# Optimization experiments

Measured on AMD Instinct MI355X. Metric: run time of the kernel, lower is better.

Reference implementation:

```python
import math
import jax, jax.numpy as jnp
from jax import lax

D_MODEL = 1024
BATCH = 8
SEQ = 8192
DEPTH = 2

CTX_LEN = 256
GRID_W = 64
QBLOCK = 128
WINDOW = 128
ROPE_THETA = 10000.0
EPS = 1e-6
NEG_INF = -1e30
D_FF = 2816
N_SUBLAYERS = 3
N_BRANCH = 4

HEAD_DIM = 64
GQA_HEADS = 4
GQA_KV_HEADS = 2
MLA_HEADS = 4
MLA_Q_RANK = 256
MLA_KV_RANK = 128
MLA_NOPE = 64
MLA_ROPE = 32
MLA_V = 64
DIFF_HEADS = 4
DIFF_QK = 32
DIFF_V = 2 * DIFF_QK
SWA_HEADS = 4
SWA_KV_HEADS = 2
BRANCH_W = 256

GQA_COLS = (GQA_HEADS + 2 * GQA_KV_HEADS) * HEAD_DIM
MLA_COLS = MLA_Q_RANK + MLA_KV_RANK + MLA_ROPE
DIFF_COLS = DIFF_HEADS * (4 * DIFF_QK + DIFF_V)
SWA_COLS = (SWA_HEADS + 2 * SWA_KV_HEADS) * HEAD_DIM
GATE_COLS = N_BRANCH * D_MODEL
IN_SPLITS = [GQA_COLS, GQA_COLS + MLA_COLS, GQA_COLS + MLA_COLS + DIFF_COLS,
             GQA_COLS + MLA_COLS + DIFF_COLS + SWA_COLS]
IN_COLS = IN_SPLITS[-1] + GATE_COLS

GQA_SCALE = HEAD_DIM ** -0.5
MLA_SCALE = (MLA_NOPE + MLA_ROPE) ** -0.5
DIFF_SCALE = DIFF_QK ** -0.5


def rms_norm(x, g):
    xf = x.astype(jnp.float32)
    y = xf * lax.rsqrt(jnp.mean(xf * xf, axis=-1, keepdims=True) + EPS)
    return (y * g.astype(jnp.float32)).astype(x.dtype)


def adaln(x, g, shift, scale):
    return rms_norm(x, g) * (1 + scale[:, None, :]) + shift[:, None, :]


def swiglu(x, w_gate, w_up, w_down):
    return (jax.nn.silu(x @ w_gate) * (x @ w_up)) @ w_down


def ffn_half(x, mod_s, g_pre, g_post, w_gate, w_up, w_down):
    u = adaln(x, g_pre, mod_s[:, 0], mod_s[:, 1])
    return x + 0.5 * mod_s[:, 2][:, None, :] * rms_norm(swiglu(u, w_gate, w_up, w_down), g_post)


def axial_rope_tables(n_tokens, rot_dim):
    rows = n_tokens // GRID_W
    row = jnp.repeat(jnp.arange(rows, dtype=jnp.float32), GRID_W)
    col = jnp.tile(jnp.arange(GRID_W, dtype=jnp.float32), rows)
    half = rot_dim // 2
    inv_freq = ROPE_THETA ** (-jnp.arange(0, half, 2, dtype=jnp.float32) / half)
    ang_r = row[:, None] * inv_freq[None, :]
    ang_c = col[:, None] * inv_freq[None, :]
    return (jnp.cos(ang_r), jnp.sin(ang_r), jnp.cos(ang_c), jnp.sin(ang_c))


def _rotate(x, cos, sin):
    n = x.shape[-1] // 2
    x1, x2 = x[..., :n], x[..., n:]
    cos, sin = cos[:, None, :], sin[:, None, :]
    return jnp.concatenate([x1 * cos - x2 * sin, x2 * cos + x1 * sin], axis=-1)


def apply_axial_rope(x, rope):
    if rope is None:
        return x
    cos_r, sin_r, cos_c, sin_c = rope
    h = x.shape[-1] // 2
    out = jnp.concatenate([_rotate(x[..., :h], cos_r, sin_r), _rotate(x[..., h:], cos_c, sin_c)], axis=-1)
    return out.astype(x.dtype)


def q_heads(q, n_kv):
    B, T, H, d = q.shape
    return q.reshape(B, T, n_kv, H // n_kv, d).transpose(0, 2, 3, 1, 4)


def kv_heads(k):
    return k.transpose(0, 2, 1, 3)


def merge_heads(o):
    B, K, G, T, d = o.shape
    return o.transpose(0, 3, 1, 2, 4).reshape(B, T, K * G * d)


def gqa_proj(h, n_heads, n_kv, rope, q_gain=None, k_gain=None):
    B, T, _ = h.shape
    q, k, v = jnp.split(h, [n_heads * HEAD_DIM, (n_heads + n_kv) * HEAD_DIM], axis=-1)
    q = q.reshape(B, T, n_heads, HEAD_DIM)
    k = k.reshape(B, T, n_kv, HEAD_DIM)
    v = v.reshape(B, T, n_kv, HEAD_DIM)
    if q_gain is not None:
        q = rms_norm(q, q_gain)
        k = rms_norm(k, k_gain)
    q = apply_axial_rope(q, rope)
    k = apply_axial_rope(k, rope)
    return q_heads(q, n_kv), kv_heads(k), kv_heads(v)


def mla_proj(h, q_gain, kv_gain, w_uq, w_ukv, rope):
    B, T, _ = h.shape
    c_q, c_kv, k_pe = jnp.split(h, [MLA_Q_RANK, MLA_Q_RANK + MLA_KV_RANK], axis=-1)
    q = (rms_norm(c_q, q_gain) @ w_uq).reshape(B, T, MLA_HEADS, MLA_NOPE + MLA_ROPE)
    kv = (rms_norm(c_kv, kv_gain) @ w_ukv).reshape(B, T, MLA_HEADS, MLA_NOPE + MLA_V)
    q_nope, q_pe = q[..., :MLA_NOPE], q[..., MLA_NOPE:]
    k_nope, v = kv[..., :MLA_NOPE], kv[..., MLA_NOPE:]
    q_pe = apply_axial_rope(q_pe, rope)
    k_pe = apply_axial_rope(k_pe[:, :, None, :], rope)
    q = jnp.concatenate([q_nope, q_pe], axis=-1)
    k = jnp.concatenate([k_nope, jnp.broadcast_to(k_pe, (B, T, MLA_HEADS, MLA_ROPE))], axis=-1)
    return q_heads(q, MLA_HEADS), kv_heads(k), kv_heads(v)


def diff_proj(h, rope):
    B, T, _ = h.shape
    q, k, v = jnp.split(h, [2 * DIFF_HEADS * DIFF_QK, 4 * DIFF_HEADS * DIFF_QK], axis=-1)
    q = apply_axial_rope(q.reshape(B, T, 2 * DIFF_HEADS, DIFF_QK), rope).reshape(B, T, DIFF_HEADS, 2, DIFF_QK)
    k = apply_axial_rope(k.reshape(B, T, 2 * DIFF_HEADS, DIFF_QK), rope).reshape(B, T, DIFF_HEADS, 2, DIFF_QK)
    v = v.reshape(B, T, DIFF_HEADS, DIFF_V)
    return (q_heads(q[..., 0, :], DIFF_HEADS), q_heads(q[..., 1, :], DIFF_HEADS),
            kv_heads(k[..., 0, :]), kv_heads(k[..., 1, :]), kv_heads(v))


def sweep_query_blocks(block_fn, *qs):
    S = qs[0].shape[-2]
    nb = S // QBLOCK

    def split(a):
        return jnp.moveaxis(a.reshape(a.shape[:-2] + (nb, QBLOCK, a.shape[-1])), -3, 0)

    out = lax.map(lambda xs: block_fn(xs[0], *xs[1]), (jnp.arange(nb), tuple(split(a) for a in qs)))
    out = jnp.moveaxis(out, 0, -3)
    return out.reshape(out.shape[:-3] + (S, out.shape[-1]))


def _scores(q, k, scale):
    return jnp.einsum('bkgqd,bktd->bkgqt', q, k, preferred_element_type=jnp.float32) * scale


def _weigh(p, v):
    return jnp.einsum('bkgqt,bktd->bkgqd', p.astype(v.dtype), v)


def _sink_column(sink, s):
    return jnp.broadcast_to(sink.astype(jnp.float32)[None, :, :, None, None], s.shape[:-1] + (1,))


def dense_attention(q, k, v, scale, sink=None):
    def block(b, qb):
        s = _scores(qb, k, scale)
        if sink is None:
            return _weigh(jax.nn.softmax(s, axis=-1), v)
        p = jax.nn.softmax(jnp.concatenate([s, _sink_column(sink, s)], axis=-1), axis=-1)[..., :-1]
        return _weigh(p, v)
    return sweep_query_blocks(block, q)


def diff_attention(q1, q2, k1, k2, v, lam, scale):
    def block(b, q1b, q2b):
        p = (jax.nn.softmax(_scores(q1b, k1, scale), axis=-1)
             - lam * jax.nn.softmax(_scores(q2b, k2, scale), axis=-1))
        return _weigh(p, v)
    return sweep_query_blocks(block, q1, q2)


def window_attention(q, k, v, k_ctx, v_ctx, sink, scale):
    S = q.shape[-2]
    pad = ((0, 0), (0, 0), (QBLOCK, QBLOCK), (0, 0))
    k_pad, v_pad = jnp.pad(k, pad), jnp.pad(v, pad)
    qi = jnp.arange(QBLOCK)[:, None]
    kj = jnp.arange(3 * QBLOCK)[None, :]
    band = jnp.abs(kj - qi - QBLOCK) <= WINDOW

    def block(b, qb):
        kb = lax.dynamic_slice_in_dim(k_pad, b * QBLOCK, 3 * QBLOCK, axis=2)
        vb = lax.dynamic_slice_in_dim(v_pad, b * QBLOCK, 3 * QBLOCK, axis=2)
        j = (b - 1) * QBLOCK + kj
        allowed = band & (j >= 0) & (j < S)
        s_lat = jnp.where(allowed, _scores(qb, kb, scale), NEG_INF)
        s_ctx = _scores(qb, k_ctx, scale)
        s = jnp.concatenate([s_ctx, s_lat, _sink_column(sink, s_lat)], axis=-1)
        p = jax.nn.softmax(s, axis=-1)[..., :-1]
        return _weigh(p, jnp.concatenate([v_ctx, vb], axis=2))
    return sweep_query_blocks(block, q)


def diff_finish(o, gain, lam_init):
    return merge_heads(rms_norm(o, gain) * (1 - lam_init))


def diff_lambda_init(layer):
    return 0.8 - 0.6 * math.exp(-0.3 * layer)


def merge_branches(h_gate, outs, w_branch, w_out):
    g = jax.nn.sigmoid(h_gate.reshape(h_gate.shape[:-1] + (N_BRANCH, D_MODEL)))
    y = g[..., 0, :] * (outs[0] @ w_branch[0])
    for i in range(1, N_BRANCH):
        y = y + g[..., i, :] * (outs[i] @ w_branch[i])
    return y @ w_out


def token_mixers(u, u_c, w_in, gqa_q_norm, gqa_k_norm, mla_q_norm, mla_kv_norm, mla_w_uq, mla_w_ukv,
                 diff_lambda, diff_subln, swa_sink, w_branch, w_out, lam_init, ropes, need_ctx):
    h = jnp.split(u @ w_in, IN_SPLITS, axis=-1)
    hc = jnp.split(u_c @ w_in, IN_SPLITS, axis=-1)
    sink = swa_sink.reshape(SWA_KV_HEADS, SWA_HEADS // SWA_KV_HEADS)
    lf = diff_lambda.astype(jnp.float32)
    lam = jnp.exp(jnp.sum(lf[0] * lf[1])) - jnp.exp(jnp.sum(lf[2] * lf[3])) + lam_init

    def cat(a_ctx, a_lat):
        return jnp.concatenate([a_ctx, a_lat], axis=2)

    qa, ka, va = gqa_proj(h[0], GQA_HEADS, GQA_KV_HEADS, ropes[HEAD_DIM], gqa_q_norm, gqa_k_norm)
    qa_c, ka_c, va_c = gqa_proj(hc[0], GQA_HEADS, GQA_KV_HEADS, None, gqa_q_norm, gqa_k_norm)
    qm, km, vm = mla_proj(h[1], mla_q_norm, mla_kv_norm, mla_w_uq, mla_w_ukv, ropes[MLA_ROPE])
    qm_c, km_c, vm_c = mla_proj(hc[1], mla_q_norm, mla_kv_norm, mla_w_uq, mla_w_ukv, None)
    q1, q2, k1, k2, vd = diff_proj(h[2], ropes[DIFF_QK])
    q1_c, q2_c, k1_c, k2_c, vd_c = diff_proj(hc[2], None)
    qs, ks, vs = gqa_proj(h[3], SWA_HEADS, SWA_KV_HEADS, ropes[HEAD_DIM])
    qs_c, ks_c, vs_c = gqa_proj(hc[3], SWA_HEADS, SWA_KV_HEADS, None)

    outs = [merge_heads(dense_attention(qa, cat(ka_c, ka), cat(va_c, va), GQA_SCALE)),
            merge_heads(dense_attention(qm, cat(km_c, km), cat(vm_c, vm), MLA_SCALE)),
            diff_finish(diff_attention(q1, q2, cat(k1_c, k1), cat(k2_c, k2), cat(vd_c, vd), lam, DIFF_SCALE),
                        diff_subln, lam_init),
            merge_heads(window_attention(qs, ks, vs, ks_c, vs_c, sink, GQA_SCALE))]
    y = merge_branches(h[4], outs, w_branch, w_out)
    if not need_ctx:
        return y, None
    outs_c = [merge_heads(dense_attention(qa_c, ka_c, va_c, GQA_SCALE)),
              merge_heads(dense_attention(qm_c, km_c, vm_c, MLA_SCALE)),
              diff_finish(diff_attention(q1_c, q2_c, k1_c, k2_c, vd_c, lam, DIFF_SCALE), diff_subln, lam_init),
              merge_heads(dense_attention(qs_c, ks_c, vs_c, GQA_SCALE, sink))]
    return y, merge_branches(hc[4], outs_c, w_branch, w_out)

# ... rest of the reference not shown
```

## Files before the change

kernel.hip:

```cpp
#include <hip/hip_runtime.h>
#include <hip/hip_cooperative_groups.h>
#include <cstdio>
#include <cstdint>
namespace cg = cooperative_groups;

#define LAS __attribute__((address_space(3)))
typedef unsigned short bf16_t;
typedef short bf16x8 __attribute__((ext_vector_type(8)));
typedef short s16x4 __attribute__((ext_vector_type(4)));
typedef float f32x4 __attribute__((ext_vector_type(4)));
typedef float f32x16 __attribute__((ext_vector_type(16)));
typedef unsigned u32x4 __attribute__((ext_vector_type(4)));
typedef unsigned u32x2 __attribute__((ext_vector_type(2)));

constexpr int DM = 1024, NB = 8, SEQ = 8192, CTX = 256, RPB = SEQ + CTX, R = NB * RPB, DFF = 2816;
constexpr int NHIN = 2304, INCOLS = 6304, GATE0 = 2208;
constexpr int MODW = 9216;
constexpr float EPS = 1e-6f;
constexpr float LOG2E = 1.4426950408889634f;
constexpr float QS_GQA = 0.125f * LOG2E, QS_MLA = 0.10206207261596577f * LOG2E, QS_DIFF = 0.17677669529663687f * LOG2E;

constexpr size_t MiB = 1u << 20;
constexpr size_t WS_MOD = 0;
constexpr size_t WS_XC = 2 * MiB;
// ... 85 lines not shown
                    for (int n = 0; n < 2; ++n)
#pragma unroll
                        for (int e = 0; e < 4; ++e) { const float g = acc[ai][0][m][n][e], up = acc[ai][1][m][n][e]; h[n * 4 + e] = g * sigmoidf_(g) * up; }
                    u32x4 w; w.x = cvt_pk_bf16(h[0], h[1]); w.y = cvt_pk_bf16(h[2], h[3]); w.z = cvt_pk_bf16(h[4], h[5]); w.w = cvt_pk_bf16(h[6], h[7]);
                    *(u32x4*)rowp = w; }
        } else if (mode == 3) {
            const int col0 = u.pn * BM + wc * 32 + 8 * fq;
#pragma unroll
            for (int ai = 0; ai < 2; ++ai)
#pragma unroll
                for (int m = 0; m < 4; ++m) { bf16_t* rowp = O + (size_t)(row0 + ai * HALF + m * 16) * ldc + col0;
#pragma unroll
                    for (int bj = 0; bj < 2; ++bj) { const f32x4 v0 = acc[ai][bj][m][0], v1 = acc[ai][bj][m][1];
                        u32x4 w; w.x = cvt_pk_bf16(sigmoidf_(v0[0]), sigmoidf_(v0[1])); w.y = cvt_pk_bf16(sigmoidf_(v0[2]), sigmoidf_(v0[3]));
                        w.z = cvt_pk_bf16(sigmoidf_(v1[0]), sigmoidf_(v1[1])); w.w = cvt_pk_bf16(sigmoidf_(v1[2]), sigmoidf_(v1[3]));
                        *(u32x4*)(rowp + bj * HALF) = w; } }
        } else {
            const int gcol0 = u.pn * BM + wc * 32 + 8 * fq, col0 = u.pn * 64 + wc * 16 + 4 * fq;
#pragma unroll
            for (int ai = 0; ai < 2; ++ai)
#pragma unroll
                for (int m = 0; m < 4; ++m) { float y0 = 0.f, y1 = 0.f, y2 = 0.f, y3 = 0.f;
                    const bf16_t* gp = (const bf16_t*)scr + (size_t)(row0 + ai * HALF + m * 16) * 4096 + gcol0;
#pragma unroll
                    for (int bj = 0; bj < 2; ++bj) { const u32x4 w = *(const u32x4*)(gp + bj * HALF); const f32x4 v0 = acc[ai][bj][m][0], v1 = acc[ai][bj][m][1];
                        y0 += bflo(w.x) * v0[0] + bflo(w.z) * v1[0]; y1 += bfhi(w.x) * v0[1] + bfhi(w.z) * v1[1];
                        y2 += bflo(w.y) * v0[2] + bflo(w.w) * v1[2]; y3 += bfhi(w.y) * v0[3] + bfhi(w.w) * v1[3]; }
                    u32x2 o; o.x = cvt_pk_bf16(y0, y1); o.y = cvt_pk_bf16(y2, y3);
                    *(u32x2*)(O + (size_t)(row0 + ai * HALF + m * 16) * ldc + col0) = o; }
        }
    }
};

template <class Sched>
__device__ __forceinline__ void gemm_phase(LAS unsigned char* lds, const Gemm g, const Sched& S, const Epi& E) {
    const int tid = ptid(), wid = __builtin_amdgcn_readfirstlane(tid >> 6), lane = tid & 63, wr = wid >> 2, wc = wid & 3, fr = lane & 15, fq = lane >> 4;
    const int K = g.K, nt = K / BK;
    unsigned voffA[2], voffB[2];
#pragma unroll
    for (int i = 0; i < 2; ++i) { int Rr, C; stage_rc(tid * 16 + i * 8192, Rr, C); const int Rb = (Rr & ~31) + perm32(Rr & 31);
        voffA[i] = (unsigned)(Rr * g.lda + C) * 2u; voffB[i] = (unsigned)(Rb * g.ldb + C) * 2u; }
    const size_t kstep = (size_t)(BK * 2);
    const size_t hsA = (size_t)HALF * g.lda * 2, hsB = (size_t)HALF * g.ldb * 2;
    const size_t tsA = 2 * hsA, tsB = 2 * hsB;
    const unsigned ldsw = (unsigned)wid * 1024u;
    const int aoff = lds_byte(wr * 64 + fr, fq * 8), boff = lds_byte(wc * 32 + fr, fq * 8);
#define PG8_SA(b, h) (((b) * 2 + (h)) * HTB)
#define PG8_SB(b, h) ((4 + (b) * 2 + (h)) * HTB)
#define PG8_STAGE(bufoff, gbase, voff) do { _Pragma("unroll") for (int _i = 0; _i < 2; ++_i) \
        __builtin_amdgcn_global_load_lds((const unsigned*)((const char*)(gbase) + (voff)[_i]), (LAS unsigned*)(lds + (bufoff) + ldsw + _i * 8192), 16, 0, 0); } while (0)
#define PG8_LDA(dst, b, h) do { _Pragma("unroll") for (int m = 0; m < 4; ++m) _Pragma("unroll") for (int k = 0; k < 2; ++k) dst[m][k] = *(const LAS bf16x8*)(lds + PG8_SA(b, h) + aoff + m * 2048 + k * 1024); } while (0)
#define PG8_LDB(dst, b, h) do { _Pragma("unroll") for (int n = 0; n < 2; ++n) _Pragma("unroll") for (int k = 0; k < 2; ++k) dst[n][k] = *(const LAS bf16x8*)(lds + PG8_SB(b, h) + boff + n * 2048 + k * 1024); } while (0)
#define PG8_MMA(ai, bj, At, Bt) do { __builtin_amdgcn_s_setprio(1); _Pragma("unroll") for (int m = 0; m < 4; ++m) _Pragma("unroll") for (int n = 0; n < 2; ++n) _Pragma("unroll") for (int k = 0; k < 2; ++k) \
        acc[ai][bj][m][n] = __builtin_amdgcn_mfma_f32_16x16x32_bf16(Bt[n][k], At[m][k], acc[ai][bj][m][n], 0, 0, 0); __builtin_amdgcn_s_setprio(0); } while (0)
#define PG8_WAIT_V(n) asm volatile("s_waitcnt vmcnt(" #n ")" ::: "memory")
#define PG8_WAIT_L(n) asm volatile("s_waitcnt lgkmcnt(" #n ")" ::: "memory")
#define PG8_BAR __builtin_amdgcn_s_barrier()
#define PG8_SCHED __builtin_amdgcn_sched_barrier(0)
#define PG8_UA(u) ((const char*)((u).kind ? g.A2 : g.A) + (size_t)(u).pm * tsA)
#define PG8_UB(u) ((const char*)((u).kind ? g.Bt2 : g.Bt) + (size_t)(u).pn * tsB)
    Unit cur, nxt; int ui = 0;
    if (!S.next(0, cur)) return;
    f32x4 acc[2][2][4][2];
#pragma unroll
    for (int a = 0; a < 2; ++a)
#pragma unroll
        for (int b = 0; b < 2; ++b)
#pragma unroll
            for (int m = 0; m < 4; ++m)
#pragma unroll
                for (int n = 0; n < 2; ++n) acc[a][b][m][n] = (f32x4){0.f, 0.f, 0.f, 0.f};
    bf16x8 At[4][2], B0[2][2], B1[2][2];
    const char* cA = PG8_UA(cur); const char* cB = PG8_UB(cur);
    {
        PG8_STAGE(PG8_SB(0, 0), cB, voffB); PG8_STAGE(PG8_SB(0, 1), cB + hsB, voffB); PG8_STAGE(PG8_SA(0, 0), cA, voffA); PG8_STAGE(PG8_SA(0, 1), cA + hsA, voffA);
        if (wr == 1) PG8_BAR;
        PG8_WAIT_V(2); PG8_BAR;
        PG8_STAGE(PG8_SB(1, 0), cB + kstep, voffB); PG8_STAGE(PG8_SA(1, 0), cA + kstep, voffA); PG8_STAGE(PG8_SB(1, 1), cB + hsB + kstep, voffB);
        PG8_WAIT_V(6); PG8_BAR;
    }
    for (;;) {
        const bool has_next = S.next(ui + 1, nxt);
        const char* nA = has_next ? PG8_UA(nxt) : cA; const char* nB = has_next ? PG8_UB(nxt) : cB;
        for (int t = 0; t < nt; t += 2) {
            const bool last = (t == nt - 2);
            const char* a1 = cA + (size_t)(t + 1) * kstep;
            const char* a2 = last ? nA : cA + (size_t)(t + 2) * kstep; const char* b2 = last ? nB : cB + (size_t)(t + 2) * kstep;
            const char* a3 = a2 + kstep; const char* b3 = b2 + kstep;
            PG8_LDB(B0, 0, 0); PG8_LDB(B1, 0, 1); PG8_SCHED; PG8_LDA(At, 0, 0); PG8_STAGE(PG8_SA(1, 1), a1 + hsA, voffA);
            PG8_WAIT_V(8); PG8_WAIT_L(0); PG8_BAR; PG8_MMA(0, 0, At, B0); PG8_MMA(0, 1, At, B1); PG8_BAR; PG8_SCHED;
            PG8_LDA(At, 0, 1); PG8_STAGE(PG8_SB(0, 0), b2, voffB); PG8_STAGE(PG8_SB(0, 1), b2 + hsB, voffB); PG8_STAGE(PG8_SA(0, 0), a2, voffA);
            PG8_WAIT_V(8); PG8_WAIT_L(0); PG8_BAR; PG8_MMA(1, 0, At, B0); PG8_MMA(1, 1, At, B1); PG8_BAR; PG8_SCHED;
            PG8_LDB(B0, 1, 0); PG8_LDB(B1, 1, 1); PG8_SCHED; PG8_LDA(At, 1, 0); PG8_STAGE(PG8_SA(0, 1), a2 + hsA, voffA);
            PG8_WAIT_V(8); PG8_WAIT_L(0); PG8_BAR; PG8_MMA(0, 0, At, B0); PG8_MMA(0, 1, At, B1); PG8_BAR; PG8_SCHED;
            PG8_LDA(At, 1, 1); PG8_STAGE(PG8_SB(1, 0), b3, voffB); PG8_STAGE(PG8_SB(1, 1), b3 + hsB, voffB); PG8_STAGE(PG8_SA(1, 0), a3, voffA);
            PG8_WAIT_V(8); PG8_WAIT_L(0); PG8_BAR; PG8_MMA(1, 0, At, B0); PG8_MMA(1, 1, At, B1); PG8_BAR; PG8_SCHED;
        }
        if (wr == 0) PG8_BAR;
        E(acc, cur, wr, wc, fr, fq);
        if (!has_next) break;
#pragma unroll
        for (int a = 0; a < 2; ++a)
#pragma unroll
            for (int b = 0; b < 2; ++b)
#pragma unroll
                for (int m = 0; m < 4; ++m)
#pragma unroll
                    for (int n = 0; n < 2; ++n) acc[a][b][m][n] = (f32x4){0.f, 0.f, 0.f, 0.f};
        cur = nxt; cA = nA; cB = nB; ++ui;
        if (wr == 1) PG8_BAR;
    }
    PG8_WAIT_V(0);
    PG8_BAR;
#undef PG8_SA
#undef PG8_SB
#undef PG8_STAGE
#undef PG8_LDA
#undef PG8_LDB
#undef PG8_MMA
#undef PG8_WAIT_V
#undef PG8_WAIT_L
#undef PG8_BAR
#undef PG8_SCHED
#undef PG8_UA
#undef PG8_UB
}
}

struct Args {
    const float* x; const float* c; const float* ctx; const float* c_ctx; const float* w_mod; const float* b_mod; const float* g_pre; const float* g_post;
    const float* w_gate; const float* w_up; const float* w_down; const float* w_in; const float* gqa_qn; const float* gqa_kn; const float* mla_qn; const float* mla_kvn;
    const float* w_uq; const float* w_ukv; const float* dlam; const float* dsub; const float* sink; const float* w_branch; const float* w_out;
    float* out; unsigned char* ws; int ph_lo, ph_hi;
};
typedef const __attribute__((address_space(4))) Args CArgs;

template <class F>
__device__ __forceinline__ void conv_item(bf16_t* WT, int K, int nblk, int item, LAS float* scr, int lane, const F& f) {
    const int kb = item / nblk, nb = item % nblk, k0 = 64 * kb, n0 = 32 * nb;
#pragma unroll 8
    for (int i = 0; i < 32; ++i) { const int kk = 2 * i + (lane >> 5); scr[kk * 33 + (lane & 31)] = f(n0 + (lane & 31), k0 + kk); }
    asm volatile("s_waitcnt lgkmcnt(0)" ::: "memory");
    const int c = lane & 7;
#pragma unroll
    for (int j = 0; j < 4; ++j) { const int n = (lane >> 3) + 8 * j; const LAS float* s = scr + (8 * c) * 33 + n;
        u32x4 o; o.x = pk2(s[0 * 33], s[1 * 33]); o.y = pk2(s[2 * 33], s[3 * 33]); o.z = pk2(s[4 * 33], s[5 * 33]); o.w = pk2(s[6 * 33], s[7 * 33]);
        *(u32x4*)(WT + (size_t)(n0 + n) * K + k0 + 8 * c) = o; }
    asm volatile("s_waitcnt lgkmcnt(0)" ::: "memory");
}

__device__ __forceinline__ void p0_phase(CArgs& a, LAS unsigned char* lds) {
    const int tid = ptid(), lane = tid & 63, wave = tid >> 6;
// ... 166 lines not shown
#pragma unroll
            for (int c = 0; c < 4; ++c) vst[(384 + c * 64 + lane) * (VSTR / 2)] = h[1440 + c * 64 + lane];
#pragma unroll
            for (int c = 0; c < 6; ++c) { float v = bf2f(h[1696 + c * 64 + lane]); v = rope64(v, lane, lat, tab, prow, pcol); if (c < 4) v *= QS_GQA; h[1696 + c * 64 + lane] = (bf16_t)f2bf(v); }
#pragma unroll
            for (int c = 0; c < 2; ++c) vst[(640 + c * 64 + lane) * (VSTR / 2)] = h[2080 + c * 64 + lane];
        }
        __syncthreads();
        bf16_t* vt = VT + (size_t)b * 768 * RPB + t0;
        for (int p = tid; p < 768 * 8; p += 512) { const int vr = p >> 3, seg = p & 7;
            const LAS u32x2* s = (const LAS u32x2*)(lds + vr * VSTR + seg * 16); const u32x2 lo = s[0], hi = s[1];
            *(u32x4*)(vt + (size_t)vr * RPB + seg * 8) = (u32x4){lo.x, lo.y, hi.x, hi.y}; }
        __syncthreads();
    }
}

__device__ __forceinline__ int crow(int r, int hi) { return (r & 3) + 8 * (r >> 2) + 4 * hi; }
constexpr int AT_KBUF = 64 * (96 * 2 + 16);
constexpr int AT_VSTR = 144, AT_VBUF = 64 * AT_VSTR;
constexpr int AT_K0 = 0, AT_V0 = 2 * AT_KBUF, AT_WS = AT_V0 + 2 * AT_VBUF;

struct AttnSrc { const bf16_t* Q; int ldq; const bf16_t* K1; int ldk1; const bf16_t* K2; int ldk2; const bf16_t* VT; };

template <int DQK, bool WIN>
__device__ __forceinline__ void attn_pass(const AttnSrc& s, int NT, int lo, int q0lat, float sink_l2, bool has_sink, LAS unsigned char* lds, f32x16 (&o)[2]) {
    constexpr int KSTR = DQK * 2 + 16, NCH = DQK / 8, NKS = DQK / 16;
    const int tid = ptid(), lane = tid & 63, r32 = lane & 31, hi = lane >> 5; const int wid = __builtin_amdgcn_readfirstlane(tid >> 6);
    LAS float* wsf = (LAS float*)(lds + AT_WS) + wid * 32;
    bf16x8 qf[NKS];
    { const bf16_t* qp = s.Q + (size_t)(wid * 32 + r32) * s.ldq + 8 * hi;
#pragma unroll
        for (int ks = 0; ks < NKS; ++ks) qf[ks] = *(const bf16x8*)(qp + 16 * ks); }
    o[0] = (f32x16){}; o[1] = (f32x16){};
    float mhat = -1e30f, lsum = 0.f;
    const int kkey0 = tid / NCH, kc0 = tid % NCH;
    const int kkey1 = (tid + 512) / NCH, kc1 = (tid + 512) % NCH;
    const bool kv0 = tid < 64 * NCH, kv1 = (DQK == 96) && (tid < 256);
    const int vdv = tid >> 3, vseg = tid & 7;
    u32x4 kr0, kr1, vr;
    auto kaddr = [&](int key, int c) -> const bf16_t* { return (DQK == 96 && c >= 8) ? s.K2 + (size_t)key * s.ldk2 + (c - 8) * 8 : s.K1 + (size_t)key * s.ldk1 + c * 8; };
#define AT_TILE(i) ((i) < 4 ? (i) : lo - 4 + (i))
#define AT_GLOAD(i) do { const int key0_ = AT_TILE(i) * 64; \
        if (kv0) kr0 = *(const u32x4*)kaddr(key0_ + kkey0, kc0); if (kv1) kr1 = *(const u32x4*)kaddr(key0_ + kkey1, kc1); \
        vr = *(const u32x4*)(s.VT + (size_t)vdv * RPB + key0_ + vseg * 8); } while (0)
#define AT_LSTORE(buf) do { if (kv0) *(LAS u32x4*)(lds + AT_K0 + (buf) * AT_KBUF + kkey0 * KSTR + kc0 * 16) = kr0; \
        if (kv1) *(LAS u32x4*)(lds + AT_K0 + (buf) * AT_KBUF + kkey1 * KSTR + kc1 * 16) = kr1; \
        *(LAS u32x4*)(lds + AT_V0 + (buf) * AT_VBUF + vdv * AT_VSTR + vseg * 16) = vr; } while (0)
    AT_GLOAD(0); AT_LSTORE(0);
    __syncthreads();
    for (int i = 0; i < NT; ++i) {
        const int buf = i & 1;
        if (i + 1 < NT) AT_GLOAD(i + 1);
        const LAS unsigned char* kb = lds + AT_K0 + buf * AT_KBUF + r32 * KSTR + hi * 16;
        f32x16 s0 = (f32x16){}, s1 = (f32x16){};
#pragma unroll
        for (int ks = 0; ks < NKS; ++ks) {
            const bf16x8 a0 = *(const LAS bf16x8*)(kb + ks * 32), a1 = *(const LAS bf16x8*)(kb + 32 * KSTR + ks * 32);
            s0 = __builtin_amdgcn_mfma_f32_32x32x16_bf16(a0, qf[ks], s0, 0, 0, 0);
            s1 = __builtin_amdgcn_mfma_f32_32x32x16_bf16(a1, qf[ks], s1, 0, 0, 0);
        }
        if (WIN && i >= 4) {
            const int jb = AT_TILE(i) * 64 - CTX + 4 * hi, qi = q0lat + wid * 32 + r32;
#pragma unroll
            for (int r = 0; r < 16; ++r) { const int j = jb + (r & 3) + 8 * (r >> 2); const int d0 = qi - j, d1 = qi - (j + 32);
                if (d0 > 128 || d0 < -128) s0[r] = -1e30f; if (d1 > 128 || d1 < -128) s1[r] = -1e30f; }
        }
        float rm = s0[0];
#pragma unroll
        for (int r = 1; r < 16; ++r) rm = fmaxf(rm, s0[r]);
#pragma unroll
        for (int r = 0; r < 16; ++r) rm = fmaxf(rm, s1[r]);
        rm = fmaxf(rm, __shfl_xor(rm, 32));
        if (__any(rm > mhat + 8.f)) {
            const float nm = fmaxf(mhat, rm), f = fexp2(mhat - nm);
            lsum *= f; mhat = nm;
            if (hi == 0) wsf[r32] = f;
#pragma unroll
            for (int r = 0; r < 16; ++r) { const float fr_ = wsf[crow(r, hi)]; o[0][r] *= fr_; o[1][r] *= fr_; }
        }
        float ps = 0.f;
#pragma unroll
        for (int r = 0; r < 16; ++r) { s0[r] = fexp2(s0[r] - mhat); s1[r] = fexp2(s1[r] - mhat); ps += s0[r] + s1[r]; }
        lsum += ps;
        bf16x8 pa[4];
#pragma unroll
        for (int kk = 0; kk < 4; ++kk) {
            u32x4 w;
            if (kk < 2) { w.x = pk2(s0[8 * kk + 0], s0[8 * kk + 1]); w.y = pk2(s0[8 * kk + 2], s0[8 * kk + 3]); w.z = pk2(s0[8 * kk + 4], s0[8 * kk + 5]); w.w = pk2(s0[8 * kk + 6], s0[8 * kk + 7]); }
            else { const int k2 = kk - 2; w.x = pk2(s1[8 * k2 + 0], s1[8 * k2 + 1]); w.y = pk2(s1[8 * k2 + 2], s1[8 * k2 + 3]); w.z = pk2(s1[8 * k2 + 4], s1[8 * k2 + 5]); w.w = pk2(s1[8 * k2 + 6], s1[8 * k2 + 7]); }
            pa[kk] = __builtin_bit_cast(bf16x8, w);
        }
        const LAS unsigned char* vb = lds + AT_V0 + buf * AT_VBUF + r32 * AT_VSTR + hi * 8;
#pragma unroll
        for (int dvb = 0; dvb < 2; ++dvb)
#pragma unroll
            for (int kk = 0; kk < 4; ++kk) {
                const u32x2 lo_ = *(const LAS u32x2*)(vb + dvb * 32 * AT_VSTR + kk * 32), hi_ = *(const LAS u32x2*)(vb + dvb * 32 * AT_VSTR + kk * 32 + 16);
                const bf16x8 bv = __builtin_bit_cast(bf16x8, (u32x4){lo_.x, lo_.y, hi_.x, hi_.y});
                o[dvb] = __builtin_amdgcn_mfma_f32_32x32x16_bf16(pa[kk], bv, o[dvb], 0, 0, 0);
            }
        if (i + 1 < NT) AT_LSTORE(buf ^ 1);
        __syncthreads();
    }
    float lt = lsum + __shfl_xor(lsum, 32);
    if (has_sink) lt += fexp2(sink_l2 - mhat);
    if (hi == 0) wsf[r32] = frcp(lt);
#pragma unroll
    for (int r = 0; r < 16; ++r) { const float fr_ = wsf[crow(r, hi)]; o[0][r] *= fr_; o[1][r] *= fr_; }
#undef AT_TILE
#undef AT_GLOAD
#undef AT_LSTORE
}

__device__ __forceinline__ void attn_store(bf16_t* O, int row0, int col0, const f32x16 (&o)[2]) {
    const int tid_ = ptid(); const int lane = tid_ & 63, r32 = lane & 31, hi = lane >> 5, wid = tid_ >> 6;
#pragma unroll
    for (int dvb = 0; dvb < 2; ++dvb)
#pragma unroll
        for (int r = 0; r < 16; ++r) O[(size_t)(row0 + wid * 32 + crow(r, hi)) * 1024 + col0 + dvb * 32 + r32] = (bf16_t)f2bf(o[dvb][r]);
}

__device__ __forceinline__ void attn_unit(CArgs& a, int l, int branch, int b, int h, int qb, float lam, float lam_init, LAS unsigned char* lds) {
    const bf16_t* HIN = (const bf16_t*)(a.ws + WS_BIG) + (size_t)b * RPB * NHIN; const bf16_t* MUP = (const bf16_t*)(a.ws + WS_Y) + (size_t)b * RPB * 1024;
    const bf16_t* VT = (const bf16_t*)(a.ws + WS_VT) + (size_t)b * 768 * RPB; bf16_t* OUTS = (bf16_t*)(a.ws + WS_OUTS);
    const bool cq = qb < 0; const int qrow = cq ? 0 : CTX + 256 * qb;
    const int NTd = cq ? 4 : 132;
    const int orow0 = b * RPB + qrow;
    f32x16 o[2];
    AttnSrc s;
    if (branch == 0) {
        s.Q = HIN + (size_t)qrow * NHIN + 64 * h; s.ldq = NHIN; s.K1 = HIN + 256 + 64 * (h >> 1); s.ldk1 = NHIN; s.K2 = nullptr; s.ldk2 = 0; s.VT = VT + (size_t)(0 + 64 * (h >> 1)) * RPB;
        attn_pass<64, false>(s, NTd, 4, 0, 0.f, false, lds, o);
        attn_store(OUTS, orow0, 0 + 64 * h, o);
    } else if (branch == 1) {
        s.Q = MUP + (size_t)qrow * 1024 + 96 * h; s.ldq = 1024; s.K1 = MUP + 384 + 128 * h; s.ldk1 = 1024; s.K2 = MUP + 896; s.ldk2 = 1024; s.VT = VT + (size_t)(128 + 64 * h) * RPB;
        attn_pass<96, false>(s, NTd, 4, 0, 0.f, false, lds, o);
        attn_store(OUTS, orow0, 256 + 64 * h, o);
    } else if (branch == 2) {
        f32x16 o2[2];
        s.Q = HIN + (size_t)qrow * NHIN + 928 + 64 * h; s.ldq = NHIN; s.K1 = HIN + 1184 + 64 * h; s.ldk1 = NHIN; s.K2 = nullptr; s.ldk2 = 0; s.VT = VT + (size_t)(384 + 64 * h) * RPB;
        attn_pass<32, false>(s, NTd, 4, 0, 0.f, false, lds, o);
        s.Q += 32; s.K1 += 32;
        attn_pass<32, false>(s, NTd, 4, 0, 0.f, false, lds, o2);
        const int lane = ptid() & 63, r32 = lane & 31;
// ... 31 lines not shown
    for (int idx = vcu; idx < NB * 16; idx += G) attn_unit(a, l, (idx >> 2) & 3, idx >> 4, idx & 3, -1, lam, lam_init, lds);
}

constexpr int NPHASE = 2 + 32;
__global__ void __launch_bounds__(512, 2) fwd_kernel(Args a_) {
    extern __shared__ __attribute__((aligned(16))) unsigned char lds_raw[];
    LAS unsigned char* lds = (LAS unsigned char*)lds_raw;
    cg::grid_group grid = cg::this_grid();
    const int lo = a_.ph_lo, hi = a_.ph_hi < NPHASE ? a_.ph_hi : NPHASE;
    for (int ph = lo; ph < hi; ++ph) {
        CArgs* ap_ = (CArgs*)__builtin_amdgcn_kernarg_segment_ptr(); asm volatile("" : "+s"(ap_) :: "memory"); CArgs& a = *ap_;
        int G = gridDim.x, bx = blockIdx.x; asm volatile("" : "+s"(G), "+s"(bx));
        if (ph == 0) p0_phase(a, lds);
        else if (ph == 1) row_phase(a, 0, true, nullptr, 0, 0.f, (bf16_t*)(a.ws + WS_U), 0, 0);
        else {
            const int l = (ph - 2) / 16, k = (ph - 2) % 16;
            unsigned char* ws = a.ws;
            const unsigned char* wb = ws + WS_W + (size_t)l * W_LAYER;
            bf16_t* U = (bf16_t*)(ws + WS_U); bf16_t* Yb = (bf16_t*)(ws + WS_Y); bf16_t* BIG = (bf16_t*)(ws + WS_BIG);
            if (k == 5) prep_phase(a, l, lds);
#ifndef X_ATTN
            else if (k == 6) attn_phase(a, l, lds);
#endif
            else if (k == 2) row_phase(a, l, l == 0, Yb, 0, 0.5f, U, 1, l);
            else if (k == 12) row_phase(a, l, false, BIG, 1, 1.0f, U, 2, l);
            else if (k == 15) row_phase(a, l, false, Yb, 2, 0.5f, l == 0 ? U : nullptr, 0, l + 1);
            else {
                pg8::Gemm g; pg8::Epi E; int N; int dual = 0; int Mrows = R;
                g.A2 = nullptr; g.Bt2 = nullptr; E.scr = nullptr;
                if (k == 0 || k == 13) { const int s = k == 13; g.A = U; g.Bt = (const bf16_t*)(wb + W_GU + s * W_GU_SZ); g.lda = 1024; g.ldb = 1024; g.K = 1024; N = 5632; E.mode = 1; E.O = BIG; E.ldc = DFF; }
                else if (k == 1 || k == 14) { const int s = k == 14; g.A = BIG; g.Bt = (const bf16_t*)(wb + W_D + s * W_D_SZ); g.lda = DFF; g.ldb = DFF; g.K = DFF; N = 1024; E.mode = 0; E.O = Yb; E.ldc = 1024; }
                else if (k == 3) { g.A = U; g.Bt = (const bf16_t*)(wb + W_IN); g.lda = 1024; g.ldb = 1024; g.K = 1024; N = NHIN; E.mode = 0; E.O = BIG; E.ldc = NHIN; }
                else if (k == 4) { g.A = BIG + 512; g.Bt = (const bf16_t*)(wb + W_MLA); g.lda = NHIN; g.ldb = 384; g.K = 384; N = 1024; E.mode = 0; E.O = Yb; E.ldc = 1024; }
                else if (k == 7 || k == 9) { const size_t ro = (size_t)(k == 9) * (R / 2) * 1024; Mrows = R / 2;
                    g.A = U + ro; g.Bt = (const bf16_t*)(wb + W_G); g.lda = 1024; g.ldb = 1024; g.K = 1024; N = 4096; E.mode = 3; E.O = BIG; E.ldc = 4096; }
                else if (k == 8 || k == 10) { const size_t ro = (size_t)(k == 10) * (R / 2) * 1024; Mrows = R / 2;
                    g.A = (const bf16_t*)(ws + WS_OUTS) + ro; g.Bt = (const bf16_t*)(wb + W_BR); g.lda = 1024; g.ldb = 1024; g.K = 1024; N = 4096; E.mode = 4; E.O = Yb + ro; E.ldc = 1024; E.scr = (u32x4*)BIG; }
                else { g.A = Yb; g.Bt = (const bf16_t*)(wb + W_OUT); g.lda = 1024; g.ldb = 1024; g.K = 1024; N = 1024; E.mode = 0; E.O = BIG; E.ldc = 1024; }
                pg8::StaticOrder S; S.init(Mrows, N, G, bx, dual);
                pg8::gemm_phase(lds, g, S, E);
            }
        }
        if (ph + 1 < hi) {
            asm volatile("s_waitcnt vmcnt(0) lgkmcnt(0)" ::: "memory");
            __syncthreads();
            if (ptid() < 64) { __builtin_amdgcn_fence(__ATOMIC_RELEASE, "agent"); asm volatile("s_waitcnt vmcnt(0)" ::: "memory"); }
            grid.sync();
            __builtin_amdgcn_fence(__ATOMIC_ACQUIRE, "agent");
            asm volatile("s_waitcnt vmcnt(0)" ::: "memory");
        }
    }
}

extern "C" void kernel_launch(void* const* d_in, const int* in_sizes, int n_in, void* d_out, int out_size, void* d_ws, size_t ws_size, hipStream_t stream) {
    static int grid = 0;
    if (grid == 0) {
        int dev = 0, cus = 0;
        if (hipGetDevice(&dev) != hipSuccess || hipDeviceGetAttribute(&cus, hipDeviceAttributeMultiprocessorCount, dev) != hipSuccess) { grid = -1; return; }
        if (hipFuncSetAttribute((const void*)fwd_kernel, hipFuncAttributeMaxDynamicSharedMemorySize, LDS_BYTES) != hipSuccess) { fprintf(stderr, "hipFuncSetAttribute failed\n"); grid = -1; return; }
        int per_cu = 0;
        if (hipOccupancyMaxActiveBlocksPerMultiprocessor(&per_cu, (const void*)fwd_kernel, 512, LDS_BYTES) != hipSuccess || per_cu < 1) fprintf(stderr, "occupancy query: %d\n", per_cu);
        (void)hipGetLastError();
        grid = cus;
        if (ws_size < WS_END) { fprintf(stderr, "workspace too small\n"); grid = -1; return; }
    }
    if (grid < 0) return;
    Args a{};
    const float** p = (const float**)&a;
    for (int i = 0; i < 23; ++i) p[i] = (const float*)d_in[i];
    a.out = (float*)d_out; a.ws = (unsigned char*)d_ws; a.ph_lo = 0; a.ph_hi = 1000;
    void* args[] = {&a};
    hipError_t e = hipLaunchCooperativeKernel((const void*)fwd_kernel, dim3(grid), dim3(512), args, LDS_BYTES, stream);
    if (e != hipSuccess) fprintf(stderr, "cooperative launch failed: %s\n", hipGetErrorString(e));
// ... 2 lines not shown
```

Measured before the change: 18.61 ms.

## Skip zero blocks in branch GEMM, fold max into attention MFMA, deepen prefetch

The branch-projection GEMM (k==8/10) is made to exploit block-diagonal structure: each K step issues MFMAs only for the one output quadrant matching its branch, skipping the work on zero weight blocks. The attention inner loop seeds the QK^T MFMA accumulator with the negated running max, so scores arrive already shifted. It also uses a 3-way max tree and prefetches K/V two tiles ahead with extra registers. The split point of the gate/branch GEMMs changes from R/2 to 32768 rows. The zero-skip is only correct if the branch weights really are block-diagonal in this layout, and the extra prefetch registers may lower occupancy.

```diff
diff --git a/kernel.hip b/kernel.hip
--- a/kernel.hip
+++ b/kernel.hip
@@ -141,7 +141,7 @@
     }
 };
 
-template <class Sched>
+template <bool ZSKIP, class Sched>
 __device__ __forceinline__ void gemm_phase(LAS unsigned char* lds, const Gemm g, const Sched& S, const Epi& E) {
     const int tid = ptid(), wid = __builtin_amdgcn_readfirstlane(tid >> 6), lane = tid & 63, wr = wid >> 2, wc = wid & 3, fr = lane & 15, fq = lane >> 4;
     const int K = g.K, nt = K / BK;
@@ -162,6 +162,10 @@
 #define PG8_LDB(dst, b, h) do { _Pragma("unroll") for (int n = 0; n < 2; ++n) _Pragma("unroll") for (int k = 0; k < 2; ++k) dst[n][k] = *(const LAS bf16x8*)(lds + PG8_SB(b, h) + boff + n * 2048 + k * 1024); } while (0)
 #define PG8_MMA(ai, bj, At, Bt) do { __builtin_amdgcn_s_setprio(1); _Pragma("unroll") for (int m = 0; m < 4; ++m) _Pragma("unroll") for (int n = 0; n < 2; ++n) _Pragma("unroll") for (int k = 0; k < 2; ++k) \
         acc[ai][bj][m][n] = __builtin_amdgcn_mfma_f32_16x16x32_bf16(Bt[n][k], At[m][k], acc[ai][bj][m][n], 0, 0, 0); __builtin_amdgcn_s_setprio(0); } while (0)
+#define PG8_MMA1(ai, bj, nn, At, Bt) do { __builtin_amdgcn_s_setprio(1); _Pragma("unroll") for (int m = 0; m < 4; ++m) _Pragma("unroll") for (int k = 0; k < 2; ++k) \
+        acc[ai][bj][m][nn] = __builtin_amdgcn_mfma_f32_16x16x32_bf16(Bt[nn][k], At[m][k], acc[ai][bj][m][nn], 0, 0, 0); __builtin_amdgcn_s_setprio(0); } while (0)
+#define PG8_MMAZ(ai, At) do { if (zbr == 0) PG8_MMA1(ai, 0, 0, At, B0); else if (zbr == 1) PG8_MMA1(ai, 0, 1, At, B0); else if (zbr == 2) PG8_MMA1(ai, 1, 0, At, B1); else PG8_MMA1(ai, 1, 1, At, B1); } while (0)
+#define PG8_MM2(ai, At) do { if constexpr (ZSKIP) PG8_MMAZ(ai, At); else { PG8_MMA(ai, 0, At, B0); PG8_MMA(ai, 1, At, B1); } } while (0)
 #define PG8_WAIT_V(n) asm volatile("s_waitcnt vmcnt(" #n ")" ::: "memory")
 #define PG8_WAIT_L(n) asm volatile("s_waitcnt lgkmcnt(" #n ")" ::: "memory")
 #define PG8_BAR __builtin_amdgcn_s_barrier()
@@ -192,18 +196,18 @@
         const bool has_next = S.next(ui + 1, nxt);
         const char* nA = has_next ? PG8_UA(nxt) : cA; const char* nB = has_next ? PG8_UB(nxt) : cB;
         for (int t = 0; t < nt; t += 2) {
-            const bool last = (t == nt - 2);
+            const bool last = (t == nt - 2); const int zbr = t >> 2;
             const char* a1 = cA + (size_t)(t + 1) * kstep;
             const char* a2 = last ? nA : cA + (size_t)(t + 2) * kstep; const char* b2 = last ? nB : cB + (size_t)(t + 2) * kstep;
             const char* a3 = a2 + kstep; const char* b3 = b2 + kstep;
             PG8_LDB(B0, 0, 0); PG8_LDB(B1, 0, 1); PG8_SCHED; PG8_LDA(At, 0, 0); PG8_STAGE(PG8_SA(1, 1), a1 + hsA, voffA);
-            PG8_WAIT_V(8); PG8_WAIT_L(0); PG8_BAR; PG8_MMA(0, 0, At, B0); PG8_MMA(0, 1, At, B1); PG8_BAR; PG8_SCHED;
+            PG8_WAIT_V(8); PG8_WAIT_L(0); PG8_BAR; PG8_MM2(0, At); PG8_BAR; PG8_SCHED;
             PG8_LDA(At, 0, 1); PG8_STAGE(PG8_SB(0, 0), b2, voffB); PG8_STAGE(PG8_SB(0, 1), b2 + hsB, voffB); PG8_STAGE(PG8_SA(0, 0), a2, voffA);
-            PG8_WAIT_V(8); PG8_WAIT_L(0); PG8_BAR; PG8_MMA(1, 0, At, B0); PG8_MMA(1, 1, At, B1); PG8_BAR; PG8_SCHED;
+            PG8_WAIT_V(8); PG8_WAIT_L(0); PG8_BAR; PG8_MM2(1, At); PG8_BAR; PG8_SCHED;
             PG8_LDB(B0, 1, 0); PG8_LDB(B1, 1, 1); PG8_SCHED; PG8_LDA(At, 1, 0); PG8_STAGE(PG8_SA(0, 1), a2 + hsA, voffA);
-            PG8_WAIT_V(8); PG8_WAIT_L(0); PG8_BAR; PG8_MMA(0, 0, At, B0); PG8_MMA(0, 1, At, B1); PG8_BAR; PG8_SCHED;
+            PG8_WAIT_V(8); PG8_WAIT_L(0); PG8_BAR; PG8_MM2(0, At); PG8_BAR; PG8_SCHED;
             PG8_LDA(At, 1, 1); PG8_STAGE(PG8_SB(1, 0), b3, voffB); PG8_STAGE(PG8_SB(1, 1), b3 + hsB, voffB); PG8_STAGE(PG8_SA(1, 0), a3, voffA);
-            PG8_WAIT_V(8); PG8_WAIT_L(0); PG8_BAR; PG8_MMA(1, 0, At, B0); PG8_MMA(1, 1, At, B1); PG8_BAR; PG8_SCHED;
+            PG8_WAIT_V(8); PG8_WAIT_L(0); PG8_BAR; PG8_MM2(1, At); PG8_BAR; PG8_SCHED;
         }
         if (wr == 0) PG8_BAR;
         E(acc, cur, wr, wc, fr, fq);
@@ -227,6 +231,9 @@
 #undef PG8_LDA
 #undef PG8_LDB
 #undef PG8_MMA
+#undef PG8_MMA1
+#undef PG8_MMAZ
+#undef PG8_MM2
 #undef PG8_WAIT_V
 #undef PG8_WAIT_L
 #undef PG8_BAR
@@ -459,32 +466,35 @@
 #pragma unroll
         for (int ks = 0; ks < NKS; ++ks) qf[ks] = *(const bf16x8*)(qp + 16 * ks); }
     o[0] = (f32x16){}; o[1] = (f32x16){};
-    float mhat = -1e30f, lsum = 0.f;
+    f32x16 negm = (f32x16){}; asm volatile("" : "+v"(negm));
+    float mhat = 0.f, lsum = 0.f;
     const int kkey0 = tid / NCH, kc0 = tid % NCH;
     const int kkey1 = (tid + 512) / NCH, kc1 = (tid + 512) % NCH;
     const bool kv0 = tid < 64 * NCH, kv1 = (DQK == 96) && (tid < 256);
     const int vdv = tid >> 3, vseg = tid & 7;
-    u32x4 kr0, kr1, vr;
+    u32x4 kr0 = (u32x4){}, kr1 = (u32x4){}, vr = (u32x4){}, kn0 = (u32x4){}, kn1 = (u32x4){}, vn = (u32x4){};
     auto kaddr = [&](int key, int c) -> const bf16_t* { return (DQK == 96 && c >= 8) ? s.K2 + (size_t)key * s.ldk2 + (c - 8) * 8 : s.K1 + (size_t)key * s.ldk1 + c * 8; };
 #define AT_TILE(i) ((i) < 4 ? (i) : lo - 4 + (i))
-#define AT_GLOAD(i) do { const int key0_ = AT_TILE(i) * 64; \
-        if (kv0) kr0 = *(const u32x4*)kaddr(key0_ + kkey0, kc0); if (kv1) kr1 = *(const u32x4*)kaddr(key0_ + kkey1, kc1); \
-        vr = *(const u32x4*)(s.VT + (size_t)vdv * RPB + key0_ + vseg * 8); } while (0)
-#define AT_LSTORE(buf) do { if (kv0) *(LAS u32x4*)(lds + AT_K0 + (buf) * AT_KBUF + kkey0 * KSTR + kc0 * 16) = kr0; \
-        if (kv1) *(LAS u32x4*)(lds + AT_K0 + (buf) * AT_KBUF + kkey1 * KSTR + kc1 * 16) = kr1; \
-        *(LAS u32x4*)(lds + AT_V0 + (buf) * AT_VBUF + vdv * AT_VSTR + vseg * 16) = vr; } while (0)
-    AT_GLOAD(0); AT_LSTORE(0);
+#define AT_GLOAD(K0, K1, V, i) do { const int key0_ = AT_TILE(i) * 64; \
+        if (kv0) K0 = *(const u32x4*)kaddr(key0_ + kkey0, kc0); if (kv1) K1 = *(const u32x4*)kaddr(key0_ + kkey1, kc1); \
+        V = *(const u32x4*)(s.VT + (size_t)vdv * RPB + key0_ + vseg * 8); } while (0)
+#define AT_LSTORE(K0, K1, V, buf) do { if (kv0) *(LAS u32x4*)(lds + AT_K0 + (buf) * AT_KBUF + kkey0 * KSTR + kc0 * 16) = K0; \
+        if (kv1) *(LAS u32x4*)(lds + AT_K0 + (buf) * AT_KBUF + kkey1 * KSTR + kc1 * 16) = K1; \
+        *(LAS u32x4*)(lds + AT_V0 + (buf) * AT_VBUF + vdv * AT_VSTR + vseg * 16) = V; } while (0)
+#define MX3(a, b, c) __builtin_fmaxf(__builtin_fmaxf((a), (b)), (c))
+    AT_GLOAD(kr0, kr1, vr, 0); AT_LSTORE(kr0, kr1, vr, 0);
+    if (NT > 1) AT_GLOAD(kr0, kr1, vr, 1);
     __syncthreads();
     for (int i = 0; i < NT; ++i) {
         const int buf = i & 1;
-        if (i + 1 < NT) AT_GLOAD(i + 1);
+        if (i + 2 < NT) AT_GLOAD(kn0, kn1, vn, i + 2);
         const LAS unsigned char* kb = lds + AT_K0 + buf * AT_KBUF + r32 * KSTR + hi * 16;
-        f32x16 s0 = (f32x16){}, s1 = (f32x16){};
+        f32x16 s0, s1;
 #pragma unroll
         for (int ks = 0; ks < NKS; ++ks) {
             const bf16x8 a0 = *(const LAS bf16x8*)(kb + ks * 32), a1 = *(const LAS bf16x8*)(kb + 32 * KSTR + ks * 32);
-            s0 = __builtin_amdgcn_mfma_f32_32x32x16_bf16(a0, qf[ks], s0, 0, 0, 0);
-            s1 = __builtin_amdgcn_mfma_f32_32x32x16_bf16(a1, qf[ks], s1, 0, 0, 0);
+            if (ks == 0) { s0 = __builtin_amdgcn_mfma_f32_32x32x16_bf16(a0, qf[0], negm, 0, 0, 0); s1 = __builtin_amdgcn_mfma_f32_32x32x16_bf16(a1, qf[0], negm, 0, 0, 0); }
+            else { s0 = __builtin_amdgcn_mfma_f32_32x32x16_bf16(a0, qf[ks], s0, 0, 0, 0); s1 = __builtin_amdgcn_mfma_f32_32x32x16_bf16(a1, qf[ks], s1, 0, 0, 0); }
         }
         if (WIN && i >= 4) {
             const int jb = AT_TILE(i) * 64 - CTX + 4 * hi, qi = q0lat + wid * 32 + r32;
@@ -492,29 +502,37 @@
             for (int r = 0; r < 16; ++r) { const int j = jb + (r & 3) + 8 * (r >> 2); const int d0 = qi - j, d1 = qi - (j + 32);
                 if (d0 > 128 || d0 < -128) s0[r] = -1e30f; if (d1 > 128 || d1 < -128) s1[r] = -1e30f; }
         }
-        float rm = s0[0];
-#pragma unroll
-        for (int r = 1; r < 16; ++r) rm = fmaxf(rm, s0[r]);
-#pragma unroll
-        for (int r = 0; r < 16; ++r) rm = fmaxf(rm, s1[r]);
-        rm = fmaxf(rm, __shfl_xor(rm, 32));
-        if (__any(rm > mhat + 8.f)) {
-            const float nm = fmaxf(mhat, rm), f = fexp2(mhat - nm);
-            lsum *= f; mhat = nm;
-            if (hi == 0) wsf[r32] = f;
-#pragma unroll
-            for (int r = 0; r < 16; ++r) { const float fr_ = wsf[crow(r, hi)]; o[0][r] *= fr_; o[1][r] *= fr_; }
-        }
-        float ps = 0.f;
-#pragma unroll
-        for (int r = 0; r < 16; ++r) { s0[r] = fexp2(s0[r] - mhat); s1[r] = fexp2(s1[r] - mhat); ps += s0[r] + s1[r]; }
-        lsum += ps;
+        float ra = MX3(s0[0], s0[1], s1[0]), rb = MX3(s0[2], s0[3], s1[1]); ra = MX3(ra, s1[2], s1[3]);
+#pragma unroll
+        for (int r = 4; r < 16; r += 4) { ra = MX3(ra, s0[r], s0[r + 1]); rb = MX3(rb, s0[r + 2], s0[r + 3]); ra = MX3(ra, s1[r], s1[r + 1]); rb = MX3(rb, s1[r + 2], s1[r + 3]); }
+        float rm = __builtin_fmaxf(ra, rb);
+        rm = __builtin_fmaxf(rm, __shfl_xor(rm, 32));
+        if (i == 0 || __any(rm > 8.f)) {
+            const float dl = (i == 0) ? rm : __builtin_fmaxf(rm, 0.f);
+            mhat += dl;
+#pragma unroll
+            for (int r = 0; r < 16; ++r) { s0[r] -= dl; s1[r] -= dl; }
+#pragma unroll
+            for (int r = 0; r < 16; ++r) negm[r] = -mhat;
+            asm volatile("" : "+v"(negm));
+            if (i != 0) {
+                const float f = fexp2(-dl);
+                lsum *= f;
+                if (hi == 0) wsf[r32] = f;
+#pragma unroll
+                for (int r = 0; r < 16; ++r) { const float fr_ = wsf[crow(r, hi)]; o[0][r] *= fr_; o[1][r] *= fr_; }
+            }
+        }
+        float ps = 0.f, ps2 = 0.f;
+#pragma unroll
+        for (int r = 0; r < 16; ++r) { s0[r] = fexp2(s0[r]); s1[r] = fexp2(s1[r]); ps += s0[r]; ps2 += s1[r]; }
+        lsum += ps + ps2;
         bf16x8 pa[4];
 #pragma unroll
         for (int kk = 0; kk < 4; ++kk) {
             u32x4 w;
-            if (kk < 2) { w.x = pk2(s0[8 * kk + 0], s0[8 * kk + 1]); w.y = pk2(s0[8 * kk + 2], s0[8 * kk + 3]); w.z = pk2(s0[8 * kk + 4], s0[8 * kk + 5]); w.w = pk2(s0[8 * kk + 6], s0[8 * kk + 7]); }
-            else { const int k2 = kk - 2; w.x = pk2(s1[8 * k2 + 0], s1[8 * k2 + 1]); w.y = pk2(s1[8 * k2 + 2], s1[8 * k2 + 3]); w.z = pk2(s1[8 * k2 + 4], s1[8 * k2 + 5]); w.w = pk2(s1[8 * k2 + 6], s1[8 * k2 + 7]); }
+            if (kk < 2) { w.x = pg8::cvt_pk_bf16(s0[8 * kk + 0], s0[8 * kk + 1]); w.y = pg8::cvt_pk_bf16(s0[8 * kk + 2], s0[8 * kk + 3]); w.z = pg8::cvt_pk_bf16(s0[8 * kk + 4], s0[8 * kk + 5]); w.w = pg8::cvt_pk_bf16(s0[8 * kk + 6], s0[8 * kk + 7]); }
+            else { const int k2 = kk - 2; w.x = pg8::cvt_pk_bf16(s1[8 * k2 + 0], s1[8 * k2 + 1]); w.y = pg8::cvt_pk_bf16(s1[8 * k2 + 2], s1[8 * k2 + 3]); w.z = pg8::cvt_pk_bf16(s1[8 * k2 + 4], s1[8 * k2 + 5]); w.w = pg8::cvt_pk_bf16(s1[8 * k2 + 6], s1[8 * k2 + 7]); }
             pa[kk] = __builtin_bit_cast(bf16x8, w);
         }
         const LAS unsigned char* vb = lds + AT_V0 + buf * AT_VBUF + r32 * AT_VSTR + hi * 8;
@@ -526,8 +544,9 @@
                 const bf16x8 bv = __builtin_bit_cast(bf16x8, (u32x4){lo_.x, lo_.y, hi_.x, hi_.y});
                 o[dvb] = __builtin_amdgcn_mfma_f32_32x32x16_bf16(pa[kk], bv, o[dvb], 0, 0, 0);
             }
-        if (i + 1 < NT) AT_LSTORE(buf ^ 1);
+        if (i + 1 < NT) AT_LSTORE(kr0, kr1, vr, buf ^ 1);
         __syncthreads();
+        kr0 = kn0; kr1 = kn1; vr = vn;
     }
     float lt = lsum + __shfl_xor(lsum, 32);
     if (has_sink) lt += fexp2(sink_l2 - mhat);
@@ -537,6 +556,7 @@
 #undef AT_TILE
 #undef AT_GLOAD
 #undef AT_LSTORE
+#undef MX3
 }
 
 __device__ __forceinline__ void attn_store(bf16_t* O, int row0, int col0, const f32x16 (&o)[2]) {
@@ -634,13 +654,13 @@
                 else if (k == 1 || k == 14) { const int s = k == 14; g.A = BIG; g.Bt = (const bf16_t*)(wb + W_D + s * W_D_SZ); g.lda = DFF; g.ldb = DFF; g.K = DFF; N = 1024; E.mode = 0; E.O = Yb; E.ldc = 1024; }
                 else if (k == 3) { g.A = U; g.Bt = (const bf16_t*)(wb + W_IN); g.lda = 1024; g.ldb = 1024; g.K = 1024; N = NHIN; E.mode = 0; E.O = BIG; E.ldc = NHIN; }
                 else if (k == 4) { g.A = BIG + 512; g.Bt = (const bf16_t*)(wb + W_MLA); g.lda = NHIN; g.ldb = 384; g.K = 384; N = 1024; E.mode = 0; E.O = Yb; E.ldc = 1024; }
-                else if (k == 7 || k == 9) { const size_t ro = (size_t)(k == 9) * (R / 2) * 1024; Mrows = R / 2;
+                else if (k == 7 || k == 9) { const size_t ro = (size_t)(k == 9) * 32768 * 1024; Mrows = (k == 9) ? R - 32768 : 32768;
                     g.A = U + ro; g.Bt = (const bf16_t*)(wb + W_G); g.lda = 1024; g.ldb = 1024; g.K = 1024; N = 4096; E.mode = 3; E.O = BIG; E.ldc = 4096; }
-                else if (k == 8 || k == 10) { const size_t ro = (size_t)(k == 10) * (R / 2) * 1024; Mrows = R / 2;
+                else if (k == 8 || k == 10) { const size_t ro = (size_t)(k == 10) * 32768 * 1024; Mrows = (k == 10) ? R - 32768 : 32768;
                     g.A = (const bf16_t*)(ws + WS_OUTS) + ro; g.Bt = (const bf16_t*)(wb + W_BR); g.lda = 1024; g.ldb = 1024; g.K = 1024; N = 4096; E.mode = 4; E.O = Yb + ro; E.ldc = 1024; E.scr = (u32x4*)BIG; }
                 else { g.A = Yb; g.Bt = (const bf16_t*)(wb + W_OUT); g.lda = 1024; g.ldb = 1024; g.K = 1024; N = 1024; E.mode = 0; E.O = BIG; E.ldc = 1024; }
                 pg8::StaticOrder S; S.init(Mrows, N, G, bx, dual);
-                pg8::gemm_phase(lds, g, S, E);
+                if (k == 8 || k == 10) pg8::gemm_phase<true>(lds, g, S, E); else pg8::gemm_phase<false>(lds, g, S, E);
             }
         }
         if (ph + 1 < hi) {
```

Result: faster. 17.18 ms (-7.7%).
